# Kernel optimization log

Hardware: AMD Instinct MI355X
Metric: run time of the kernel (lower is better)

## Reference

```python
"""Hybrid diffusion / flow-matching backbone: DEPTH layers over latent tokens with an un-noised context prefix.

Inputs:  x (BATCH, SEQ, D_MODEL) latent tokens on a row-major grid of width GRID_W,
         c (BATCH, D_MODEL) conditioning vector, ctx (BATCH, CTX_LEN, D_MODEL) context tokens,
         c_ctx (D_MODEL,) learned conditioning vector for context tokens, plus per-layer weights.
Output:  (BATCH, SEQ, D_MODEL) latent stream after DEPTH layers.

Each layer (same weights for context and latent tokens, adaLN modulation from SiLU(c) or SiLU(c_ctx)):
  1. macaron half-step SwiGLU FFN (residual weight 1/2, adaLN gate)
  2. parallel token mixers on one normalised input through ONE combined input projection:
       A: grouped-query attention, QK-RMSNorm, 2-D axial rotary (latent only), 128-query block sweep
       B: differential attention (two softmax maps, learned lambda, per-head RMSNorm, (1-lambda_init))
       C: Fourier mixing: real part of 2-D DFT over (positions, group channels) per channel group
     each branch -> D_MODEL, merged by per-channel sigmoid gates (one per branch), one output projection
  3. macaron half-step SwiGLU FFN
Latent queries attend in one softmax to all latent keys plus all context keys; context queries attend
only to context keys; the Fourier mixer treats context and latent as separate sequences.
"""
import math
import jax, jax.numpy as jnp
from jax import lax

D_MODEL = 1024
BATCH = 2
SEQ = 8192
DEPTH = 2

GRID_W = 64
CTX_LEN = 256
HEAD_DIM = 64
A_HEADS = 8
A_KV_HEADS = 2
A_GROUP = A_HEADS // A_KV_HEADS
B_HEADS = 4
B_V_DIM = 2 * HEAD_DIM
C_GROUPS = 4
C_GROUP_DIM = 128
N_BRANCH = 3
BRANCH_W = 512
A_Q_W = A_HEADS * HEAD_DIM
A_KV_W = A_KV_HEADS * HEAD_DIM
B_QK_W = B_HEADS * 2 * HEAD_DIM
B_V_W = B_HEADS * B_V_DIM
C_W = C_GROUPS * C_GROUP_DIM
GATE_W = N_BRANCH * D_MODEL
IN_W = A_Q_W + 2 * A_KV_W + 2 * B_QK_W + B_V_W + C_W + GATE_W
D_FF = ((8 * D_MODEL // 3 + 127) // 128) * 128
N_MOD = 9
Q_BLOCK = 128
ROPE_THETA = 10000.0
EPS = 1e-6


def rmsnorm(x, g):
    xf = x.astype(jnp.float32)
    y = xf * lax.rsqrt(jnp.mean(xf * xf, axis=-1, keepdims=True) + EPS)
    return (y * g.astype(jnp.float32)).astype(x.dtype)


def modulate(x, shift, scale):
    return x * (1 + scale[:, None, :]) + shift[:, None, :]


def swiglu(x, wi, wo):
    g, u = jnp.split(x @ wi, 2, axis=-1)
    return (jax.nn.silu(g) * u) @ wo


def ffn_half(h, m, k, g_norm, wi, wo):
    hn = modulate(rmsnorm(h, g_norm), m[3 * k], m[3 * k + 1])
    return h + 0.5 * m[3 * k + 2][:, None, :] * swiglu(hn, wi, wo)


def axial_rope(n_tok):
    rows = n_tok // GRID_W
    row = jnp.repeat(jnp.arange(rows, dtype=jnp.float32), GRID_W)
    col = jnp.tile(jnp.arange(GRID_W, dtype=jnp.float32), rows)
    n_freq = HEAD_DIM // 4
    inv = jnp.power(ROPE_THETA, -jnp.arange(n_freq, dtype=jnp.float32) / n_freq)
    ang = jnp.concatenate([row[:, None] * inv, col[:, None] * inv], axis=-1)
    return jnp.cos(ang), jnp.sin(ang)


def apply_rope(x, cos, sin):
    shp = (1, x.shape[1]) + (1,) * (x.ndim - 3) + (x.shape[-1] // 2,)
    cs = cos.reshape(shp).astype(x.dtype)
    sn = sin.reshape(shp).astype(x.dtype)
    x1, x2 = jnp.split(x, 2, axis=-1)
    return jnp.concatenate([x1 * cs - x2 * sn, x1 * sn + x2 * cs], axis=-1)


def split_projection(z):
    sizes = (A_Q_W, A_KV_W, A_KV_W, B_QK_W, B_QK_W, B_V_W, C_W)
    idx = []
    o = 0
    for s in sizes:
        o += s
        idx.append(o)
    return jnp.split(z, idx, axis=-1)


def project_tokens(hn, w_in, qk_g, cos, sin):
    bn, n = hn.shape[:2]
    qa, ka, va, qb, kb, vb, uc, gl = split_projection(hn @ w_in)
    qa = rmsnorm(qa.reshape(bn, n, A_KV_HEADS, A_GROUP, HEAD_DIM), qk_g[0])
    ka = rmsnorm(ka.reshape(bn, n, A_KV_HEADS, HEAD_DIM), qk_g[1])
    va = va.reshape(bn, n, A_KV_HEADS, HEAD_DIM)
    qb = rmsnorm(qb.reshape(bn, n, B_HEADS, 2, HEAD_DIM), qk_g[2])
    kb = rmsnorm(kb.reshape(bn, n, B_HEADS, 2, HEAD_DIM), qk_g[3])
    vb = vb.reshape(bn, n, B_HEADS, B_V_DIM)
    if cos is not None:
        qa = apply_rope(qa, cos, sin)
        ka = apply_rope(ka, cos, sin)
        qb = apply_rope(qb, cos, sin)
        kb = apply_rope(kb, cos, sin)
    uc = uc.reshape(bn, n, C_GROUPS, C_GROUP_DIM)
    return qa, ka, va, qb, kb, vb, uc, gl


def gqa_attend(q, k, v):
    s = jnp.einsum('bqhgd,bkhd->bhgqk', q.astype(jnp.float32) * HEAD_DIM ** -0.5, k.astype(jnp.float32))
    p = jax.nn.softmax(s, axis=-1)
    return jnp.einsum('bhgqk,bkhd->bqhgd', p.astype(v.dtype), v)


def diff_attend(q, k, v, lam):
    s = jnp.einsum('bqhmd,bkhmd->bhmqk', q.astype(jnp.float32) * HEAD_DIM ** -0.5, k.astype(jnp.float32))
    p = jax.nn.softmax(s, axis=-1)
    p = p[:, :, 0] - lam * p[:, :, 1]
    return jnp.einsum('bhqk,bkhe->bqhe', p.astype(v.dtype), v)


def sweep_query_blocks(fn, q):
    bn, s = q.shape[:2]
    nb = s // Q_BLOCK
    blocks = jnp.moveaxis(q.reshape((bn, nb, Q_BLOCK) + q.shape[2:]), 1, 0)
    out = jnp.moveaxis(lax.map(fn, blocks), 0, 1)
    return out.reshape((bn, s) + out.shape[3:])


def diff_lambda(lp, lam_init):
    lpf = lp.astype(jnp.float32)
    return jnp.exp(jnp.sum(lpf[0] * lpf[1])) - jnp.exp(jnp.sum(lpf[2] * lpf[3])) + lam_init


def fourier_mix(u):
    f = jnp.fft.fft2(u.astype(jnp.float32), axes=(1, 3), norm='ortho')
    return jnp.real(f).astype(u.dtype)


def merge_branches(ya, yb, yc, gl, w_branch, w_out):
    bn, n = ya.shape[:2]
    br = jnp.stack([ya.reshape(bn, n, BRANCH_W), yb.reshape(bn, n, BRANCH_W), yc.reshape(bn, n, BRANCH_W)], axis=2)
    proj = jnp.einsum('bnie,ied->bnid', br, w_branch)
    gates = jax.nn.sigmoid(gl.reshape(bn, n, N_BRANCH, D_MODEL))
    return jnp.sum(gates * proj, axis=2) @ w_out


def setup_inputs(seed: int = 0) -> dict:
    key = jax.random.key(seed)
    ks = jax.random.split(key, 16)
    f32 = jnp.float32
    d = D_MODEL
    x = jax.random.normal(ks[0], (BATCH, SEQ, d), f32)
    c = jax.random.normal(ks[1], (BATCH, d), f32)
    ctx = jax.random.normal(ks[2], (BATCH, CTX_LEN, d), f32)
    c_ctx = jax.random.normal(ks[3], (d,), f32)
    w_ada = jax.random.normal(ks[4], (DEPTH, d, N_MOD * d), f32) * (0.5 * d ** -0.5)
    b_ada = jax.random.normal(ks[5], (DEPTH, N_MOD * d), f32) * 0.02
    norm_g = 1.0 + 0.05 * jax.random.normal(ks[6], (DEPTH, 3, d), f32)
    ffn_wi = jax.random.normal(ks[7], (DEPTH, 2, d, 2 * D_FF), f32) * d ** -0.5
    ffn_wo = jax.random.normal(ks[8], (DEPTH, 2, D_FF, d), f32) * D_FF ** -0.5
    w_in = jax.random.normal(ks[9], (DEPTH, d, IN_W), f32) * d ** -0.5
    qk_g = 1.0 + 0.05 * jax.random.normal(ks[10], (DEPTH, 4, HEAD_DIM), f32)
    diff_lam = 0.1 * jax.random.normal(ks[11], (DEPTH, 4, HEAD_DIM), f32)
    diff_subln_g = 1.0 + 0.05 * jax.random.normal(ks[12], (DEPTH, B_V_DIM), f32)
    w_branch = jax.random.normal(ks[13], (DEPTH, N_BRANCH, BRANCH_W, d), f32) * BRANCH_W ** -0.5
    w_out = jax.random.normal(ks[14], (DEPTH, d, d), f32) * d ** -0.5
    return {"x": x, "c": c, "ctx": ctx, "c_ctx": c_ctx, "w_ada": w_ada, "b_ada": b_ada,
            "norm_g": norm_g, "ffn_wi": ffn_wi, "ffn_wo": ffn_wo, "w_in": w_in, "qk_g": qk_g,
            "diff_lam": diff_lam, "diff_subln_g": diff_subln_g, "w_branch": w_branch, "w_out": w_out}


def reference(x, c, ctx, c_ctx, w_ada, b_ada, norm_g, ffn_wi, ffn_wo, w_in, qk_g,
              diff_lam, diff_subln_g, w_branch, w_out):
    cos, sin = axial_rope(x.shape[1])
    h, hc = x, ctx
    for l in range(DEPTH):
        last = l == DEPTH - 1
        ml = jnp.split(jax.nn.silu(c) @ w_ada[l] + b_ada[l], N_MOD, axis=-1)
        mc = jnp.split(jax.nn.silu(c_ctx)[None] @ w_ada[l] + b_ada[l], N_MOD, axis=-1)

        h = ffn_half(h, ml, 0, norm_g[l, 0], ffn_wi[l, 0], ffn_wo[l, 0])
        hc = ffn_half(hc, mc, 0, norm_g[l, 0], ffn_wi[l, 0], ffn_wo[l, 0])

        hn = modulate(rmsnorm(h, norm_g[l, 1]), ml[3], ml[4])
        hcn = modulate(rmsnorm(hc, norm_g[l, 1]), mc[3], mc[4])
        qa, ka, va, qb, kb, vb, uc, gl = project_tokens(hn, w_in[l], qk_g[l], cos, sin)
        qa_c, ka_c, va_c, qb_c, kb_c, vb_c, uc_c, gl_c = project_tokens(hcn, w_in[l], qk_g[l], None, None)
        lam_init = 0.8 - 0.6 * math.exp(-0.3 * l)
        lam = diff_lambda(diff_lam[l], lam_init)

        ka_all = jnp.concatenate([ka_c, ka], axis=1)
        va_all = jnp.concatenate([va_c, va], axis=1)
        kb_all = jnp.concatenate([kb_c, kb], axis=1)
        vb_all = jnp.concatenate([vb_c, vb], axis=1)
        ya = sweep_query_blocks(lambda qblk: gqa_attend(qblk, ka_all, va_all), qa)
        yb = sweep_query_blocks(lambda qblk: diff_attend(qblk, kb_all, vb_all, lam), qb)
        yb = rmsnorm(yb, diff_subln_g[l]) * (1.0 - lam_init)
        yc = fourier_mix(uc)
        h = h + ml[5][:, None, :] * merge_branches(ya, yb, yc, gl, w_branch[l], w_out[l])

        if not last:
            ya_c = gqa_attend(qa_c, ka_c, va_c)
            yb_c = rmsnorm(diff_attend(qb_c, kb_c, vb_c, lam), diff_subln_g[l]) * (1.0 - lam_init)
            yc_c = fourier_mix(uc_c)
            hc = hc + mc[5][:, None, :] * merge_branches(ya_c, yb_c, yc_c, gl_c, w_branch[l], w_out[l])

        h = ffn_half(h, ml, 2, norm_g[l, 2], ffn_wi[l, 1], ffn_wo[l, 1])
        if not last:
            hc = ffn_half(hc, mc, 2, norm_g[l, 2], ffn_wi[l, 1], ffn_wo[l, 1])
    return h
```

## Files before the change

kernel.hip:

```cpp
#include <hip/hip_runtime.h>
#include <hip/hip_cooperative_groups.h>
#include <hip/hip_bf16.h>
#include <cstdio>
#include <cstdint>
#include <cmath>
namespace cg = cooperative_groups;

#define LAS __attribute__((address_space(3)))
constexpr int LDS_BYTES = 147456, MISC_OFF = 131072 + 320, WTAB_OFF = MISC_OFF + 128;
__device__ __forceinline__ int lane_id() { int l; asm volatile("v_mbcnt_lo_u32_b32 %0, -1, 0\n\tv_mbcnt_hi_u32_b32 %0, -1, %0" : "=&v"(l)); return l; }
__device__ __forceinline__ unsigned hw_slot() { return (unsigned)__builtin_amdgcn_s_getreg((5 << 11) | 4) & 63u; }
__device__ __forceinline__ int my_tid() {
    extern __shared__ __attribute__((aligned(16))) unsigned char lds_raw[];
    const int w = ((volatile LAS int*)((LAS unsigned char*)lds_raw + WTAB_OFF))[hw_slot()];
    return __builtin_amdgcn_readfirstlane(w) * 64 + lane_id();
}

namespace pg8 {
#define PG8_LAS __attribute__((address_space(3)))
typedef unsigned short bf16_t;
typedef short bf16x8 __attribute__((ext_vector_type(8)));
typedef float f32x4 __attribute__((ext_vector_type(4)));
typedef unsigned u32x4 __attribute__((ext_vector_type(4)));
constexpr int BM = 256, BK = 64, HALF = 128, HTB = HALF * BK * 2  , STAGE_BYTES = 8 * HTB, NXCD = 8, WGM = 8;
// ... 296 lines not shown
    KRD(GL,1); GAPB(o[1]=__builtin_amdgcn_mfma_f32_32x32x16_bf16(PAF(1),VFR(5),o[1],0,0,0), C0,12); \
    KRD(GL,2); GAPB(o[0]=__builtin_amdgcn_mfma_f32_32x32x16_bf16(PAF(2),VFR(2),o[0],0,0,0), C1,0); \
    KRD(GL,3); GAPB(o[1]=__builtin_amdgcn_mfma_f32_32x32x16_bf16(PAF(2),VFR(6),o[1],0,0,0), C1,4); \
    GAPB(o[0]=__builtin_amdgcn_mfma_f32_32x32x16_bf16(PAF(3),VFR(3),o[0],0,0,0), C1,8); \
    GAPB(o[1]=__builtin_amdgcn_mfma_f32_32x32x16_bf16(PAF(3),VFR(7),o[1],0,0,0), C1,12); \
    }while(0)
  int t=1;
  #undef CMASK
  #define CMASK(P0,P1,t) do{}while(0)
  for(;t+5<NT;t+=2){
    STEP(pB0,pB1,pA0,pA1,t,true,true,true);     WAIT_BAR(2); RESC(); ROT();
    STEP(pA0,pA1,pB0,pB1,t+1,true,true,true);   WAIT_BAR(2); RESC(); ROT();
  }
  #undef CMASK
  #define CMASK(P0,P1,t) do{}while(0)
  #define ENDW(tt) do{ if((tt)+3<NT){WAIT_BAR(2);} else if((tt)+2<NT){WAIT_BAR(1);} else {WAIT_BAR(0);} }while(0)
  for(;t+1<NT;t+=2){
    STEP(pB0,pB1,pA0,pA1,t,(t+3<NT),(t+1<NT),(t+1<NT));       ENDW(t);   RESC(); ROT();
    STEP(pA0,pA1,pB0,pB1,t+1,(t+4<NT),(t+2<NT),(t+2<NT));     ENDW(t+1); RESC(); ROT();
  }
  STEP(pB0,pB1,pA0,pA1,NT-1,false,false,false); RESC();
  { float sacc=pB0[0]+pB0[1]; _Pragma("unroll") for(int r=2;r<16;++r)sacc+=pB0[r]; _Pragma("unroll") for(int r=0;r<16;++r)sacc+=pB1[r]; l_reg+=sacc;
    pw0=(u32x4){PKW(pB0,0),PKW(pB0,2),PKW(pB0,4),PKW(pB0,6)};pw1=(u32x4){PKW(pB0,8),PKW(pB0,10),PKW(pB0,12),PKW(pB0,14)};pw2=(u32x4){PKW(pB1,0),PKW(pB1,2),PKW(pB1,4),PKW(pB1,6)};pw3=(u32x4){PKW(pB1,8),PKW(pB1,10),PKW(pB1,12),PKW(pB1,14)};
    SBAR(); pv(o,vb0+sl_cur,PAF(0),PAF(1),PAF(2),PAF(3)); }
  #undef PKW
  #undef PAF
  #undef VFR
  #undef PIN
  #undef MX3
  #undef GAPA
  #undef GAPB
  #undef EX
  #undef VRD
  #undef KRD
  #undef STEP
  #undef ENDW
  {auto rr=__builtin_amdgcn_permlane32_swap(__float_as_uint(l_reg),__float_as_uint(l_reg),false,false);l_reg=__uint_as_float(rr[0])+__uint_as_float(rr[1]);}
  if(hi==0)wsf[32+r32]=l_reg;asm volatile("s_waitcnt lgkmcnt(0)":::"memory");
  float rli[16];
  #pragma unroll
  for(int r=0;r<16;++r)rli[r]=__builtin_amdgcn_rcpf(wsf[32+crow(r,hi)]);
  bf16*Ow=O0+(long)(wid*QBLK)*ldo;
  { bf16*stg=(bf16*)(shm+LDS_OST)+wid*2048;
    #pragma unroll
    for(int r=0;r<16;++r){const int orow=crow(r,hi);
      #pragma unroll
      for(int d0=0;d0<2;++d0)stg[orow*64+d0*32+r32]=__float2bfloat16(o[d0][r]*rli[r]);}
    asm volatile("s_waitcnt lgkmcnt(0)":::"memory");
    #pragma unroll
    for(int i=0;i<4;++i){const int row=i*8+(lane>>3),ch=lane&7; const u32x4 v=*(const u32x4*)(stg+row*64+ch*8); ATTN_STORE16(Ow+(long)row*ldo+ch*8,v);} }
  asm volatile("s_waitcnt lgkmcnt(0)\n\ts_barrier":::"memory");
  #undef DMA_K
  #undef DMA_V
  #undef CMASK
  #undef START
  #undef RESC
  #undef ROT
}
constexpr int ATTN_LDS_BYTES=LDS_BYTES;
#undef SBAR
#undef WAIT_BAR
}


constexpr int NWAVES = 8;
constexpr int DMODEL = 1024, NBATCH = 2, SEQL = 8192, CTXL = 256, RPB = SEQL + CTXL, MROWS = NBATCH * RPB, NLAYER = 2;
constexpr int DFF = 2816, NUP = 2 * DFF, INW = 5888, ZW = 5376, NMODV = 9, MODW = NMODV * DMODEL;
constexpr int ZQA = 0, ZKA = 512, ZVA = 640, ZQB = 768, ZKB = 1280, ZVB = 1792, ZGATE = 2304;
constexpr int TPB = RPB / 256;
constexpr float EPSN = 1e-6f;
constexpr int HN = 4096;

constexpr size_t MiB = 1u << 20, KiB = 1024;
constexpr size_t WS_CTL = 0, CTL_ZERO_BYTES = 64 * KiB;
constexpr size_t WS_MOD = 1 * MiB;
constexpr size_t WS_CAS256 = 1 * MiB + 512 * KiB;
constexpr size_t WS_HC = 2 * MiB;
constexpr size_t WS_WUP0 = 4 * MiB, WS_WDN0 = 15 * MiB, WS_WUP1 = 20 * MiB + 512 * KiB, WS_WDN1 = 31 * MiB + 512 * KiB;
constexpr size_t WS_WIN = 37 * MiB, WS_WC = 47 * MiB + 512 * KiB, WS_WBR = 48 * MiB + 512 * KiB, WS_WOUT = 51 * MiB + 512 * KiB;
constexpr size_t WS_HN = 54 * MiB;
constexpr size_t WS_Z = 87 * MiB;
constexpr size_t WS_T1T = 261 * MiB;
constexpr size_t WS_PART = WS_T1T;
constexpr size_t WS_T2 = 278 * MiB;
constexpr size_t WS_PQ = 295 * MiB;
constexpr size_t WS_CAS = 311 * MiB;
constexpr size_t WS_ROPE = 343 * MiB;
constexpr size_t WS_END = 345 * MiB;
static_assert(WS_Z + (size_t)MROWS * ZW * 2 <= WS_T1T && WS_HN + (size_t)MROWS * DMODEL * 2 <= WS_Z && WS_WOUT + 2 * MiB <= WS_HN, "ws map");
constexpr int CW_BAR = 4096;
constexpr int CW_Q = 1024;


#define GAS __attribute__((address_space(1)))
typedef unsigned short bf16;
typedef unsigned v4u __attribute__((ext_vector_type(4)));
typedef float f32x4 __attribute__((ext_vector_type(4)));
#define LDS_WAIT() asm volatile("s_waitcnt lgkmcnt(0)" ::: "memory")

__device__ __forceinline__ float bf2f(unsigned v) { return __uint_as_float(v << 16); }
__device__ __forceinline__ float bflo(unsigned w) { return __uint_as_float(w << 16); }
__device__ __forceinline__ float bfhi(unsigned w) { return __uint_as_float(w & 0xffff0000u); }
__device__ __forceinline__ unsigned pk2(float lo, float hi) { return pg8::cvt_pk_bf16(lo, hi); }
__device__ __forceinline__ float fexp(float x) { return __builtin_amdgcn_exp2f(x * 1.4426950408889634f); }
__device__ __forceinline__ float sigm(float x) { return __builtin_amdgcn_rcpf(1.0f + fexp(-x)); }
__device__ __forceinline__ float siluf(float x) { return x * sigm(x); }
__device__ __forceinline__ float shfl_xor(float v, int o) { return __builtin_bit_cast(float, __builtin_amdgcn_ds_bpermute((lane_id() ^ o) << 2, __builtin_bit_cast(int, v))); }
__device__ __forceinline__ float wave_sum(float v) {
#pragma unroll
    for (int o = 1; o < 64; o <<= 1) v += shfl_xor(v, o);
    return v;
}

namespace pg8 {
struct EpiStore {
    static constexpr bool PERM = true, AFTER_DRAIN = false;
    bf16_t* O; int ldc; int sig_from; int rbase, rmul;
    __device__ __forceinline__ void operator()(const f32x4 (&acc)[2][2][4][2], const Unit& u, int wr, int wc, int fr_, int fq_) const {
        (void)fr_; (void)fq_; const int ln_ = lane_id(); const int fr = ln_ & 15, fq = ln_ >> 4;
        const int row0 = u.pm * BM + wr * 64 + fr, col0 = u.pn * BM + wc * 32 + 8 * fq;
        const bool sg = (u.pn * BM) >= sig_from;
#pragma unroll
        for (int ai = 0; ai < 2; ++ai)
#pragma unroll
            for (int m = 0; m < 4; ++m) { const int row = row0 + ai * HALF + m * 16; bf16_t* rowp = O + (size_t)(rbase + row * rmul) * ldc + col0;
#pragma unroll
                for (int bj = 0; bj < 2; ++bj) { f32x4 v0 = acc[ai][bj][m][0], v1 = acc[ai][bj][m][1];
                    if (sg) { v0[0] = sigm(v0[0]); v0[1] = sigm(v0[1]); v0[2] = sigm(v0[2]); v0[3] = sigm(v0[3]); v1[0] = sigm(v1[0]); v1[1] = sigm(v1[1]); v1[2] = sigm(v1[2]); v1[3] = sigm(v1[3]); }
                    u32x4 w; w.x = cvt_pk_bf16(v0[0], v0[1]); w.y = cvt_pk_bf16(v0[2], v0[3]); w.z = cvt_pk_bf16(v1[0], v1[1]); w.w = cvt_pk_bf16(v1[2], v1[3]);
                    *(u32x4*)(rowp + bj * HALF) = w; } }
    }
};
struct EpiSwiGLU {
    static constexpr bool PERM = true, AFTER_DRAIN = false;
    bf16_t* H; int ldc;
    __device__ __forceinline__ void operator()(const f32x4 (&acc)[2][2][4][2], const Unit& u, int wr, int wc, int fr_, int fq_) const {
        (void)fr_; (void)fq_; const int ln_ = lane_id(); const int fr = ln_ & 15, fq = ln_ >> 4;
        const int row0 = u.pm * BM + wr * 64 + fr, col0 = u.pn * HALF + wc * 32 + 8 * fq;
#pragma unroll
        for (int ai = 0; ai < 2; ++ai)
#pragma unroll
            for (int m = 0; m < 4; ++m) { const int row = row0 + ai * HALF + m * 16; bf16_t* rowp = H + (size_t)row * ldc + col0;
                const f32x4 g0 = acc[ai][0][m][0], g1 = acc[ai][0][m][1], u0 = acc[ai][1][m][0], u1 = acc[ai][1][m][1];
                u32x4 w; w.x = cvt_pk_bf16(siluf(g0[0]) * u0[0], siluf(g0[1]) * u0[1]); w.y = cvt_pk_bf16(siluf(g0[2]) * u0[2], siluf(g0[3]) * u0[3]);
                w.z = cvt_pk_bf16(siluf(g1[0]) * u1[0], siluf(g1[1]) * u1[1]); w.w = cvt_pk_bf16(siluf(g1[2]) * u1[2], siluf(g1[3]) * u1[3]);
                *(u32x4*)rowp = w; }
    }
};
template <bool ATOMIC> struct EpiResidT {
    static constexpr bool PERM = false, AFTER_DRAIN = false;
    const float* base_lat; const float* base_ctx; float* out_lat; float* out_ctx; const float* gate; float scale;
    __device__ __forceinline__ void operator()(const f32x4 (&acc)[2][2][4][2], const Unit& u, int wr, int wc, int fr_, int fq_) const {
        (void)fr_; (void)fq_; const int ln_ = lane_id(); const int fr = ln_ & 15, fq = ln_ >> 4;
        const int b = u.pm / 33, w = u.pm % 33; const int set = (w == 0) ? 2 : b;
        const size_t toff = (w == 0) ? (size_t)b * 256 * 1024 : ((size_t)b * 8192 + (size_t)(w - 1) * 256) * 1024;
        const float* base = ((w == 0) ? base_ctx : base_lat) + toff; float* out = ((w == 0) ? out_ctx : out_lat) + toff;
        const int frr = fr;
        const int col0 = u.pn * BM + wc * 32 + 4 * fq; const float* gp = gate + set * 9216 + col0;
#pragma unroll
        for (int bj = 0; bj < 2; ++bj)
#pragma unroll
            for (int n = 0; n < 2; ++n) { const f32x4 gv = *(const f32x4*)(gp + bj * HALF + n * 16) * scale;
#pragma unroll
                for (int ai = 0; ai < 2; ++ai) {
#pragma unroll
                    for (int m = 0; m < 4; ++m) { const unsigned off = (unsigned)(ai * HALF + wr * 64 + m * 16 + frr) * 1024u + (unsigned)(col0 + bj * HALF + n * 16);
// ... 279 lines not shown
}
__device__ __forceinline__ void qk_rope(Frame& F, int l) {
    const int gw = F.bid * NWAVES + F.wave, NGW = F.G * NWAVES;
    const float* qg = F.qk_g + (size_t)l * 256;
    const float* ct = WSP(float, WS_ROPE); const float* st = ct + SEQL * 32;
    for (int row = gw; row < MROWS; row += NGW) {
        const int w = row % RPB; bf16* zr = WSP(bf16, WS_Z) + (size_t)row * ZW;
#pragma unroll
        for (int pass = 0; pass < 2; ++pass) {
            const int q = pass * 64 + F.lane; const bool act = q < 104; const int hv = act ? (q >> 2) : 0, c = q & 3;
            int col, gsel; bool isq;
            if (hv < 8) { col = ZQA + hv * 64; gsel = 0; isq = true; } else if (hv < 10) { col = ZKA + (hv - 8) * 64; gsel = 1; isq = false; }
            else if (hv < 18) { col = ZQB + (hv - 10) * 64; gsel = 2; isq = true; } else { col = ZKB + (hv - 18) * 64; gsel = 3; isq = false; }
            const v4u lo = *(const v4u*)(zr + col + 8 * c), hi = *(const v4u*)(zr + col + 32 + 8 * c);
            float x1[8], x2[8];
            x1[0] = bflo(lo.x); x1[1] = bfhi(lo.x); x1[2] = bflo(lo.y); x1[3] = bfhi(lo.y); x1[4] = bflo(lo.z); x1[5] = bfhi(lo.z); x1[6] = bflo(lo.w); x1[7] = bfhi(lo.w);
            x2[0] = bflo(hi.x); x2[1] = bfhi(hi.x); x2[2] = bflo(hi.y); x2[3] = bfhi(hi.y); x2[4] = bflo(hi.z); x2[5] = bfhi(hi.z); x2[6] = bflo(hi.w); x2[7] = bfhi(hi.w);
            float ss = 0.f;
#pragma unroll
            for (int e = 0; e < 8; ++e) ss += x1[e] * x1[e] + x2[e] * x2[e];
            ss += shfl_xor(ss, 1); ss += shfl_xor(ss, 2);
            const float rstd = 1.0f / sqrtf(ss * (1.0f / 64.0f) + EPSN);
            const float sc = isq ? attn_body::C2 : 1.0f;
            const f32x4 ga = *(const f32x4*)(qg + gsel * 64 + 8 * c), gb = *(const f32x4*)(qg + gsel * 64 + 8 * c + 4), gc = *(const f32x4*)(qg + gsel * 64 + 32 + 8 * c), gd = *(const f32x4*)(qg + gsel * 64 + 36 + 8 * c);
            f32x4 ca = {1.f, 1.f, 1.f, 1.f}, cb = ca, sa = {0.f, 0.f, 0.f, 0.f}, sb = sa;
            if (w >= CTXL) { const int s = w - CTXL; ca = *(const f32x4*)(ct + s * 32 + 8 * c); cb = *(const f32x4*)(ct + s * 32 + 8 * c + 4); sa = *(const f32x4*)(st + s * 32 + 8 * c); sb = *(const f32x4*)(st + s * 32 + 8 * c + 4); }
            float o1[8], o2[8];
#pragma unroll
            for (int e = 0; e < 8; ++e) { const float g1 = e < 4 ? ga[e & 3] : gb[e & 3], g2 = e < 4 ? gc[e & 3] : gd[e & 3], cs = e < 4 ? ca[e & 3] : cb[e & 3], sn = e < 4 ? sa[e & 3] : sb[e & 3];
                const float y1 = x1[e] * rstd * g1, y2 = x2[e] * rstd * g2; o1[e] = (y1 * cs - y2 * sn) * sc; o2[e] = (y1 * sn + y2 * cs) * sc; }
            if (act) { v4u a, b2; a.x = pk2(o1[0], o1[1]); a.y = pk2(o1[2], o1[3]); a.z = pk2(o1[4], o1[5]); a.w = pk2(o1[6], o1[7]);
                b2.x = pk2(o2[0], o2[1]); b2.y = pk2(o2[2], o2[3]); b2.z = pk2(o2[4], o2[5]); b2.w = pk2(o2[6], o2[7]);
                *(v4u*)(zr + col + 8 * c) = a; *(v4u*)(zr + col + 32 + 8 * c) = b2; }
        }
    }
}
__device__ __forceinline__ void make_pq(Frame& F) {
    const int t0 = F.bid * 512 + F.tid, NT_ = F.G * 512;
    const bf16* T1 = WSP(bf16, WS_T1T); bf16* PQ = WSP(bf16, WS_PQ);
    for (int it = t0; it < 2 * 512 * HN; it += NT_) {
        const int n = it & (HN - 1), col = (it >> 12) & 511, b = it >> 21;
        const bf16* xr = T1 + (size_t)col * MROWS + b * RPB + CTXL;
        const int nm = (HN - n) & (HN - 1);
        const float x0 = bf2f(xr[n]), x1 = bf2f(xr[n + HN]), y0 = bf2f(xr[nm]), y1 = bf2f(xr[nm + HN]);
        float sn, co, snm, com; sincospif((float)n * (1.0f / HN), &sn, &co); sincospif((float)nm * (1.0f / HN), &snm, &com);
        const float p = x0 + x1, q = (x0 - x1) * co + (y0 - y1) * snm;
        PQ[((size_t)(b * 2 + 0) * 512 + col) * HN + n] = (bf16)(pk2(p, 0.f) & 0xffffu);
        PQ[((size_t)(b * 2 + 1) * 512 + col) * HN + n] = (bf16)(pk2(q, 0.f) & 0xffffu);
    }
}
__device__ __forceinline__ void post_mix(Frame& F, int l) {
    const int gw = F.bid * NWAVES + F.wave, NGW = F.G * NWAVES;
    const float lam_init = 0.8f - 0.6f * expf(-0.3f * (float)l);
    const float* dl = F.diff_lam + (size_t)l * 256;
    const float s1 = wave_sum(dl[F.lane] * dl[64 + F.lane]), s2 = wave_sum(dl[128 + F.lane] * dl[192 + F.lane]);
    const float lam = expf(s1) - expf(s2) + lam_init;
    const float* sg = F.subln_g + (size_t)l * 128 + (F.lane & 15) * 8;
    float gsc[8];
#pragma unroll
    for (int e = 0; e < 8; ++e) gsc[e] = sg[e] * (1.0f - lam_init);
    const bf16* OB = WSP(bf16, WS_HN); const bf16* T2 = WSP(bf16, WS_T2); bf16* Z = WSP(bf16, WS_Z);
    for (int row = gw; row < MROWS; row += NGW) {
        const int b = row / RPB, w = row % RPB;
        {
            const v4u a = *(const v4u*)(OB + (size_t)row * 1024 + F.lane * 8), c2 = *(const v4u*)(OB + (size_t)row * 1024 + 512 + F.lane * 8);
            float d[8];
            d[0] = bflo(a.x) - lam * bflo(c2.x); d[1] = bfhi(a.x) - lam * bfhi(c2.x); d[2] = bflo(a.y) - lam * bflo(c2.y); d[3] = bfhi(a.y) - lam * bfhi(c2.y);
            d[4] = bflo(a.z) - lam * bflo(c2.z); d[5] = bfhi(a.z) - lam * bfhi(c2.z); d[6] = bflo(a.w) - lam * bflo(c2.w); d[7] = bfhi(a.w) - lam * bfhi(c2.w);
            float ss = 0.f;
#pragma unroll
            for (int e = 0; e < 8; ++e) ss += d[e] * d[e];
#pragma unroll
            for (int o = 1; o < 16; o <<= 1) ss += shfl_xor(ss, o);
            const float rstd = 1.0f / sqrtf(ss * (1.0f / 128.0f) + EPSN);
            v4u o; o.x = pk2(d[0] * rstd * gsc[0], d[1] * rstd * gsc[1]); o.y = pk2(d[2] * rstd * gsc[2], d[3] * rstd * gsc[3]);
            o.z = pk2(d[4] * rstd * gsc[4], d[5] * rstd * gsc[5]); o.w = pk2(d[6] * rstd * gsc[6], d[7] * rstd * gsc[7]);
            *(v4u*)(Z + (size_t)row * ZW + ZQB + F.lane * 8) = o;
        }
        {
            int mrow; float sc;
            if (w < CTXL) { mrow = b * RPB + ((CTXL - w) & (CTXL - 1)); sc = 0.5f * 0.005524271728019903f; }
            else { const int s = w - CTXL; mrow = b * RPB + CTXL + ((SEQL - s) & (SEQL - 1)); sc = 1.0f / 2048.0f; }
            const int g = F.lane >> 4, j0 = (F.lane & 15) * 8;
            const bf16* rk = T2 + (size_t)row * 512 + g * 128; const v4u mv = *(const v4u*)(T2 + (size_t)mrow * 512 + g * 128 + j0);
            float r[8];
#pragma unroll
            for (int e = 0; e < 8; ++e) r[e] = bf2f(rk[(128 - (j0 + e)) & 127]);
            v4u o; o.x = pk2((r[0] + bflo(mv.x)) * sc, (r[1] + bfhi(mv.x)) * sc); o.y = pk2((r[2] + bflo(mv.y)) * sc, (r[3] + bfhi(mv.y)) * sc);
            o.z = pk2((r[4] + bflo(mv.z)) * sc, (r[5] + bfhi(mv.z)) * sc); o.w = pk2((r[6] + bflo(mv.w)) * sc, (r[7] + bfhi(mv.w)) * sc);
            *(v4u*)(Z + (size_t)row * ZW + ZKB + F.lane * 8) = o;
        }
    }
}
template <bool PROBE> __device__ __forceinline__ void mixer_phase(Frame& F, int l) {
    constexpr int NHL = 128, NHC = 4, NAL = NBATCH * 24 * 32, NAC = NBATCH * 24;
    const int TOTAL = PROBE ? NHL + NBATCH * 16 * 32 : ((l == NLAYER - 1) ? NHL + NAL : NHL + NAL + NHC + NAC);
    unsigned* qctr = F.ctl + CW_Q + 64 * l + (PROBE ? 32 : 0);
    bf16* Z = WSP(bf16, WS_Z);
    for (;;) {
        if (F.tid == 0) F.MISC[0] = __hip_atomic_fetch_add(qctr, 1u, __ATOMIC_RELAXED, __HIP_MEMORY_SCOPE_AGENT);
        __syncthreads();
        const int it = (int)F.MISC[0];
        __syncthreads();
        if (it >= TOTAL) break;
        if (it < NHL) {
            const int b = it >> 6, r = it & 63, par = r >> 5, r2 = r & 31;
            pg8::Gemm g{WSP(bf16, WS_CAS), WSP(bf16, WS_PQ) + (size_t)(b * 2 + par) * 512 * HN, HN, 512, HN, HN, HN};
            pg8::OneUnit S{r2 >> 1, r2 & 1};
            pg8::EpiStore E{WSP(bf16, WS_T2), 512, 1 << 30, b * RPB + CTXL + par, 2};
            pg8::gemm_phase<pg8::EpiStore, pg8::OneUnit, true, true, HN, HN, HN>(F.lds, g, S, E);
        } else if (it >= NHL + NAL && it < NHL + NAL + NHC) {
            const int r = it - NHL - NAL, b = r >> 1;
            pg8::Gemm g{WSP(bf16, WS_CAS256), WSP(bf16, WS_T1T) + (size_t)b * RPB, 256, 512, 256, 256, MROWS};
            pg8::OneUnit S{0, r & 1};
            pg8::EpiStore E{WSP(bf16, WS_T2), 512, 1 << 30, b * RPB, 1};
            pg8::gemm_phase<pg8::EpiStore, pg8::OneUnit, true, true, 256, 256, MROWS>(F.lds, g, S, E);
        } else {
            int r = it - NHL, b, hu, qrow, nt;
            if (PROBE) { const int qb = r & 31; r >>= 5; hu = 8 + (r & 15); b = r >> 4; qrow = b * RPB + CTXL + qb * 256; nt = RPB / 64; }
            else if (r < NAL) { const int qb = r & 31; r >>= 5; hu = r % 24; b = r / 24; qrow = b * RPB + CTXL + qb * 256; nt = RPB / 64; }
            else { r -= NAL + NHC; hu = r % 24; b = r / 24; qrow = b * RPB; nt = CTXL / 64; }
            const bf16 *Qp, *Kp, *Vp; bf16* Op; int po;
            if (hu < 8) { Qp = Z + ZQA + hu * 64; Kp = Z + ZKA + (hu >> 2) * 64; Vp = Z + ZVA + (hu >> 2) * 64; Op = Z + ZQA + hu * 64; po = ZW; }
            else { const int j = hu - 8, h = j >> 2, mm = (j >> 1) & 1, vh = j & 1; Qp = Z + ZQB + (h * 2 + mm) * 64; Kp = Z + ZKB + (h * 2 + mm) * 64; Vp = Z + ZVB + h * 128 + vh * 64;
                   Op = WSP(bf16, WS_HN) + mm * 512 + h * 128 + vh * 64; po = 1024; }
            const size_t kv0 = (size_t)b * RPB;
            attn_body::attn_unit<8>((const attn_body::bf16*)(Qp + (size_t)qrow * ZW), ZW, (const attn_body::bf16*)(Kp + kv0 * ZW), ZW, (const attn_body::bf16*)(Vp + kv0 * ZW), ZW,
                                    (attn_body::bf16*)(Op + (size_t)qrow * po), po, nt, (char*)F.lds);
        }
    }
}

#ifndef MK_PER_PHASE
#define MK_PER_PHASE 0
#endif
constexpr int NPHASE = 1 + 13 * NLAYER;
struct Args { const float* in[15]; float* out; unsigned char* ws; int ph_lo, ph_hi; };
__device__ __forceinline__ void load_frame(Frame& F) {
    const __attribute__((address_space(4))) Args* a = (const __attribute__((address_space(4))) Args*)__builtin_amdgcn_kernarg_segment_ptr();
    asm volatile("" : "+s"(a));
    extern __shared__ __attribute__((aligned(16))) unsigned char lds_raw[];
    F.lds = (LAS unsigned char*)lds_raw; F.MISC = (volatile LAS unsigned*)(F.lds + MISC_OFF);
    int t = my_tid(); asm volatile("" : "+v"(t));
    F.tid = t; F.lane = t & 63; F.wave = __builtin_amdgcn_readfirstlane(t >> 6); F.G = gridDim.x; F.bid = blockIdx.x;
    F.x = a->in[0]; F.c = a->in[1]; F.ctx = a->in[2]; F.cctx = a->in[3]; F.w_ada = a->in[4]; F.b_ada = a->in[5]; F.norm_g = a->in[6]; F.ffn_wi = a->in[7];
    F.ffn_wo = a->in[8]; F.w_in = a->in[9]; F.qk_g = a->in[10]; F.diff_lam = a->in[11]; F.subln_g = a->in[12]; F.w_branch = a->in[13]; F.w_out = a->in[14];
    F.out = a->out; F.ws = a->ws; F.ctl = (unsigned*)(a->ws + WS_CTL);
}
#ifndef MK_MASK
#define MK_MASK 0xffffffffu
#endif
#define EN(j) (((MK_MASK) >> (j)) & 1u)
#ifndef MK_DUP
#define MK_DUP 0
#endif
#define DUP(b) for (int rep_ = 0; rep_ < (((MK_DUP) >> (b)) & 1) + 1; ++rep_)
__device__ __forceinline__ void seam_barrier() {
    const __attribute__((address_space(4))) Args* a = (const __attribute__((address_space(4))) Args*)__builtin_amdgcn_kernarg_segment_ptr();
    asm volatile("" : "+s"(a));
    extern __shared__ __attribute__((aligned(16))) unsigned char lds_raw[];
    XcdBarrier b; b.bar = (unsigned*)(a->ws + WS_CTL) + CW_BAR; b.x = xb_xcc_id(); b.st = (volatile LAS unsigned*)((LAS unsigned char*)lds_raw + MISC_OFF) + 8;
    xcd_barrier(b);
}
#define LF() Frame F; load_frame(F); float* hlat = F.out; float* hctx = WSP(float, WS_HC); const float* modl = WSP(float, WS_MOD) + (size_t)l * 3 * MODW; const float* ng = F.norm_g + (size_t)l * 3 * 1024; \
    const float* slat = (l == 0) ? F.x : hlat; const float* sctx = (l == 0) ? F.ctx : hctx; (void)hlat; (void)hctx; (void)modl; (void)ng; (void)slat; (void)sctx
__global__ void __launch_bounds__(NWAVES * 64, 2) mk_fwd(Args args) {
    cg::grid_group grid = cg::this_grid();
    const int lo = args.ph_lo, hi = args.ph_hi;
    {
        extern __shared__ __attribute__((aligned(16))) unsigned char lds_raw[];
        volatile LAS unsigned* misc = (volatile LAS unsigned*)((LAS unsigned char*)lds_raw + MISC_OFF);
        const int t0 = threadIdx.x;
        if (t0 < 32) misc[t0] = 0u;
        if ((t0 & 63) == 0) ((volatile LAS int*)((LAS unsigned char*)lds_raw + WTAB_OFF))[hw_slot()] = t0 >> 6;
        __syncthreads();
        if (hi - lo > 1) (void)xcd_barrier_post((unsigned*)(args.ws + WS_CTL) + CW_BAR, misc + 8);
    }
#define IN(k) (lo <= (k) && (k) < hi)
    if (lo < 0) grid.sync();
#define SEAM(k) do { if (IN(k) && IN((k) + 1)) { seam_barrier(); } } while (0)
    if (EN(0) && IN(0)) { const int l = 0; LF(); DUP(4) { make_mod(F); convert_weights(F, 0); make_cas(F); make_rope(F); } }
    SEAM(0);
    for (int l = 0; l < NLAYER; ++l) {
        const int p0 = 1 + 13 * l;
        if (EN(1) && IN(p0 + 0)) { LF(); if (l > 0) DUP(4) convert_weights(F, l); norm_mod(F, slat, sctx, ng, modl, 0, hctx, (l == 0) ? nullptr : WSP(float, WS_PART), DFF / 256); }
        SEAM(p0 + 0);
        if (EN(2) && IN(p0 + 1)) { LF(); pg8::Gemm g{WSP(bf16, WS_HN), WSP(bf16, WS_WUP0), MROWS, NUP, 1024, 1024, 1024}; pg8::StaticOrder S; S.init(MROWS, NUP, F.G, F.bid);
            pg8::EpiSwiGLU E{WSP(bf16, WS_Z), DFF}; DUP(1) pg8::gemm_phase<pg8::EpiSwiGLU, pg8::StaticOrder, true, true, 1024, 1024, 1024>(F.lds, g, S, E); }
        SEAM(p0 + 1);
        if (EN(3) && IN(p0 + 2)) { LF();
            { pg8::Gemm g{WSP(bf16, WS_Z), WSP(bf16, WS_WDN0), MROWS, 1024, DFF, DFF, DFF}; pg8::LatOrder S; S.init(1024, F.G, F.bid);
              pg8::EpiResid E{slat, sctx, hlat, hctx, modl + 2 * 1024, 0.5f}; for (int rep_ = 0; rep_ < ((((MK_DUP) >> 7) & 1) && l == 0 ? 4 : 1); ++rep_) pg8::gemm_phase<pg8::EpiResid, pg8::LatOrder, true, true, DFF, DFF, DFF>(F.lds, g, S, E); }
            { pg8::Gemm g{WSP(bf16, WS_Z), WSP(bf16, WS_WDN0), MROWS, 1024, 256, DFF, DFF}; pg8::CtxSplit S{F.G, F.G - 1 - F.bid, DFF / 256};
              pg8::EpiResidA E{WSP(float, WS_PART), modl + 2 * MODW + 2 * 1024, 0.5f}; pg8::gemm_phase<pg8::EpiResidA, pg8::CtxSplit, true, true, 256, DFF, DFF>(F.lds, g, S, E); } }
        SEAM(p0 + 2);
        if (EN(4) && IN(p0 + 3)) { LF(); norm_mod(F, hlat, hctx, ng + 1024, modl, 3, hctx, WSP(float, WS_PART), DFF / 256); }
        SEAM(p0 + 3);
        if (EN(5) && IN(p0 + 4)) { LF();
            { pg8::Gemm g{WSP(bf16, WS_HN), WSP(bf16, WS_WIN), MROWS, ZW, 1024, 1024, 1024}; pg8::StaticOrder S; S.init(MROWS, ZW, F.G, F.bid);
              pg8::EpiStore E{WSP(bf16, WS_Z), ZW, ZGATE, 0, 1}; DUP(5) pg8::gemm_phase<pg8::EpiStore, pg8::StaticOrder, true, true, 1024, 1024, 1024>(F.lds, g, S, E); }
            { pg8::Gemm g{WSP(bf16, WS_WC), WSP(bf16, WS_HN), 512, MROWS, 1024, 1024, 1024}; pg8::StaticOrder S; S.init(512, MROWS, F.G, F.G - 1 - F.bid);
              pg8::EpiStore E{WSP(bf16, WS_T1T), MROWS, 1 << 30, 0, 1}; DUP(5) pg8::gemm_phase<pg8::EpiStore, pg8::StaticOrder, true, true, 1024, 1024, 1024>(F.lds, g, S, E); }
        }
        SEAM(p0 + 4);
        if (EN(6) && IN(p0 + 5)) { LF(); qk_rope(F, l); make_pq(F); }
        SEAM(p0 + 5);
        if (EN(7) && IN(p0 + 6)) { LF(); mixer_phase<false>(F, l); if ((MK_DUP) & 8) mixer_phase<true>(F, l); }
        SEAM(p0 + 6);
        if (EN(8) && IN(p0 + 7)) { LF(); post_mix(F, l); }
        SEAM(p0 + 7);
        if (EN(9) && IN(p0 + 8)) { LF(); pg8::Gemm g{WSP(bf16, WS_Z), WSP(bf16, WS_WBR), MROWS, 3072, 512, ZW, 512}; pg8::MergeOrder S{F.G, F.bid, l == NLAYER - 1};
            pg8::EpiMerge E{WSP(bf16, WS_Z), WSP(bf16, WS_HN)}; DUP(6) pg8::gemm_phase<pg8::EpiMerge, pg8::MergeOrder, true, true, 512, ZW, 512>(F.lds, g, S, E); }
        SEAM(p0 + 8);
        if (EN(10) && IN(p0 + 9)) { LF();
            { pg8::Gemm g{WSP(bf16, WS_HN), WSP(bf16, WS_WOUT), MROWS, 1024, 1024, 1024, 1024}; pg8::LatOrder S; S.init(1024, F.G, F.bid);
              pg8::EpiResid E{hlat, hctx, hlat, hctx, modl + 5 * 1024, 1.0f}; pg8::gemm_phase<pg8::EpiResid, pg8::LatOrder, true, true, 1024, 1024, 1024>(F.lds, g, S, E); }
            if (l < NLAYER - 1) { pg8::Gemm g{WSP(bf16, WS_HN), WSP(bf16, WS_WOUT), MROWS, 1024, 256, 1024, 1024}; pg8::CtxSplit S{F.G, F.G - 1 - F.bid, 4};
              pg8::EpiResidA E{WSP(float, WS_PART), modl + 2 * MODW + 5 * 1024, 1.0f}; pg8::gemm_phase<pg8::EpiResidA, pg8::CtxSplit, true, true, 256, 1024, 1024>(F.lds, g, S, E); } }
        SEAM(p0 + 9);
        if (EN(11) && IN(p0 + 10)) { LF(); norm_mod(F, hlat, hctx, ng + 2048, modl, 6, (l == 0) ? hctx : nullptr, (l == 0) ? WSP(float, WS_PART) : nullptr, 4); }
        SEAM(p0 + 10);
        if (EN(12) && IN(p0 + 11)) { LF(); pg8::Gemm g{WSP(bf16, WS_HN), WSP(bf16, WS_WUP1), MROWS, NUP, 1024, 1024, 1024}; pg8::StaticOrder S; S.init(MROWS, NUP, F.G, F.bid);
            pg8::EpiSwiGLU E{WSP(bf16, WS_Z), DFF}; DUP(1) pg8::gemm_phase<pg8::EpiSwiGLU, pg8::StaticOrder, true, true, 1024, 1024, 1024>(F.lds, g, S, E); }
        SEAM(p0 + 11);
        if (EN(13) && IN(p0 + 12)) { LF();
            { pg8::Gemm g{WSP(bf16, WS_Z), WSP(bf16, WS_WDN1), MROWS, 1024, DFF, DFF, DFF}; pg8::LatOrder S; S.init(1024, F.G, F.bid);
              pg8::EpiResid E{hlat, hctx, hlat, hctx, modl + 8 * 1024, 0.5f}; pg8::gemm_phase<pg8::EpiResid, pg8::LatOrder, true, true, DFF, DFF, DFF>(F.lds, g, S, E); }
            if (l < NLAYER - 1) { pg8::Gemm g{WSP(bf16, WS_Z), WSP(bf16, WS_WDN1), MROWS, 1024, 256, DFF, DFF}; pg8::CtxSplit S{F.G, F.G - 1 - F.bid, DFF / 256};
              pg8::EpiResidA E{WSP(float, WS_PART), modl + 2 * MODW + 8 * 1024, 0.5f}; pg8::gemm_phase<pg8::EpiResidA, pg8::CtxSplit, true, true, 256, DFF, DFF>(F.lds, g, S, E); } }
        SEAM(p0 + 12);
    }
#undef IN
#undef SEAM
}

extern "C" void kernel_launch(void* const* d_in, const int* in_sizes, int n_in, void* d_out, int out_size, void* d_ws, size_t ws_size, hipStream_t stream) {
    static int grid = 0;
    if (grid == 0) {
        if (n_in != 15 || ws_size < WS_END) { fprintf(stderr, "kernel_launch: need 15 inputs and >= %zu bytes of workspace; got n_in %d, ws %zu\n", (size_t)WS_END, n_in, ws_size); grid = -1; return; }
        int dev = 0, cus = 0, per_cu = 0;
        if (hipGetDevice(&dev) != hipSuccess || hipDeviceGetAttribute(&cus, hipDeviceAttributeMultiprocessorCount, dev) != hipSuccess) { grid = -1; return; }
        if (hipFuncSetAttribute((const void*)mk_fwd, hipFuncAttributeMaxDynamicSharedMemorySize, LDS_BYTES) != hipSuccess) { fprintf(stderr, "kernel_launch: hipFuncSetAttribute failed\n"); grid = -1; return; }
        if (hipOccupancyMaxActiveBlocksPerMultiprocessor(&per_cu, (const void*)mk_fwd, NWAVES * 64, LDS_BYTES) != hipSuccess || per_cu < 1) { fprintf(stderr, "kernel_launch: occupancy query says %d\n", per_cu); per_cu = 1; }
        (void)hipGetLastError();
        grid = cus * per_cu;
    }
    if (grid < 0) return;
    (void)hipMemsetAsync((char*)d_ws + WS_CTL, 0, CTL_ZERO_BYTES, stream);
    Args a{};
    for (int i = 0; i < 15; ++i) a.in[i] = (const float*)d_in[i];
    a.out = (float*)d_out; a.ws = (unsigned char*)d_ws;
#if MK_PER_PHASE
    for (int p = 0; p < NPHASE; ++p) { a.ph_lo = p; a.ph_hi = p + 1; hipLaunchKernelGGL(mk_fwd, dim3(grid), dim3(NWAVES * 64), LDS_BYTES, stream, a); }
#else
    a.ph_lo = 0; a.ph_hi = NPHASE;
    void* kargs[] = {&a};
    hipError_t e = hipLaunchCooperativeKernel((const void*)mk_fwd, dim3(grid), dim3(NWAVES * 64), kargs, LDS_BYTES, stream);
    if (e != hipSuccess) fprintf(stderr, "kernel_launch: cooperative launch failed: %s (grid %d)\n", hipGetErrorString(e), grid);
#endif
}
```

Measured before the change: 4.617 ms.

## Split latent Hartley GEMM along K and move context Hartley out of mixer queue

The latent Fourier-mix GEMM (K=4096) is split into two K-halves, each written to its own buffer (T2 and a second buffer aliased onto T1T). The post-mix consumer sums both partials for latent rows. The goal is more, shorter work items in the dynamic mixer queue, which should cut tail imbalance against the attention items. The small context Hartley GEMMs move into the earlier rope/pq phase, and the probe variant is removed. The cost is extra partial-buffer traffic and an added read in post-mix. Reusing T1T as the second buffer is only safe if nothing still reads T1T during the mixer phase.

```diff
diff --git a/kernel.hip b/kernel.hip
--- a/kernel.hip
+++ b/kernel.hip
@@ -402,6 +402,7 @@
 constexpr size_t WS_Z = 87 * MiB;
 constexpr size_t WS_T1T = 261 * MiB;
 constexpr size_t WS_PART = WS_T1T;
+constexpr size_t WS_T2B = WS_T1T;
 constexpr size_t WS_T2 = 278 * MiB;
 constexpr size_t WS_PQ = 295 * MiB;
 constexpr size_t WS_CAS = 311 * MiB;
@@ -847,20 +848,32 @@
             if (w < CTXL) { mrow = b * RPB + ((CTXL - w) & (CTXL - 1)); sc = 0.5f * 0.005524271728019903f; }
             else { const int s = w - CTXL; mrow = b * RPB + CTXL + ((SEQL - s) & (SEQL - 1)); sc = 1.0f / 2048.0f; }
             const int g = F.lane >> 4, j0 = (F.lane & 15) * 8;
-            const bf16* rk = T2 + (size_t)row * 512 + g * 128; const v4u mv = *(const v4u*)(T2 + (size_t)mrow * 512 + g * 128 + j0);
-            float r[8];
+            const bf16* rk = T2 + (size_t)row * 512 + g * 128; v4u mv = *(const v4u*)(T2 + (size_t)mrow * 512 + g * 128 + j0);
+            float r[8], mm_[8];
 #pragma unroll
             for (int e = 0; e < 8; ++e) r[e] = bf2f(rk[(128 - (j0 + e)) & 127]);
-            v4u o; o.x = pk2((r[0] + bflo(mv.x)) * sc, (r[1] + bfhi(mv.x)) * sc); o.y = pk2((r[2] + bflo(mv.y)) * sc, (r[3] + bfhi(mv.y)) * sc);
-            o.z = pk2((r[4] + bflo(mv.z)) * sc, (r[5] + bfhi(mv.z)) * sc); o.w = pk2((r[6] + bflo(mv.w)) * sc, (r[7] + bfhi(mv.w)) * sc);
+            mm_[0] = bflo(mv.x); mm_[1] = bfhi(mv.x); mm_[2] = bflo(mv.y); mm_[3] = bfhi(mv.y); mm_[4] = bflo(mv.z); mm_[5] = bfhi(mv.z); mm_[6] = bflo(mv.w); mm_[7] = bfhi(mv.w);
+            if (w >= CTXL) { const bf16* T2B = WSP(bf16, WS_T2B); const bf16* rk2 = T2B + (size_t)row * 512 + g * 128; mv = *(const v4u*)(T2B + (size_t)mrow * 512 + g * 128 + j0);
+#pragma unroll
+                for (int e = 0; e < 8; ++e) r[e] += bf2f(rk2[(128 - (j0 + e)) & 127]);
+                mm_[0] += bflo(mv.x); mm_[1] += bfhi(mv.x); mm_[2] += bflo(mv.y); mm_[3] += bfhi(mv.y); mm_[4] += bflo(mv.z); mm_[5] += bfhi(mv.z); mm_[6] += bflo(mv.w); mm_[7] += bfhi(mv.w); }
+            v4u o; o.x = pk2((r[0] + mm_[0]) * sc, (r[1] + mm_[1]) * sc); o.y = pk2((r[2] + mm_[2]) * sc, (r[3] + mm_[3]) * sc);
+            o.z = pk2((r[4] + mm_[4]) * sc, (r[5] + mm_[5]) * sc); o.w = pk2((r[6] + mm_[6]) * sc, (r[7] + mm_[7]) * sc);
             *(v4u*)(Z + (size_t)row * ZW + ZKB + F.lane * 8) = o;
         }
     }
 }
-template <bool PROBE> __device__ __forceinline__ void mixer_phase(Frame& F, int l) {
-    constexpr int NHL = 128, NHC = 4, NAL = NBATCH * 24 * 32, NAC = NBATCH * 24;
-    const int TOTAL = PROBE ? NHL + NBATCH * 16 * 32 : ((l == NLAYER - 1) ? NHL + NAL : NHL + NAL + NHC + NAC);
-    unsigned* qctr = F.ctl + CW_Q + 64 * l + (PROBE ? 32 : 0);
+__device__ __forceinline__ void hartley_ctx(Frame& F) {
+    for (int r = F.bid; r < 4; r += F.G) { const int b = r >> 1;
+        pg8::Gemm g{WSP(bf16, WS_CAS256), WSP(bf16, WS_T1T) + (size_t)b * RPB, 256, 512, 256, 256, MROWS};
+        pg8::OneUnit S{0, r & 1};
+        pg8::EpiStore E{WSP(bf16, WS_T2), 512, 1 << 30, b * RPB, 1};
+        pg8::gemm_phase<pg8::EpiStore, pg8::OneUnit, true, true, 256, 256, MROWS>(F.lds, g, S, E); }
+}
+__device__ __forceinline__ void mixer_phase(Frame& F, int l) {
+    constexpr int NAL = NBATCH * 24 * 32, NHL = 256, NAC = NBATCH * 24;
+    const int TOTAL = (l == NLAYER - 1) ? NAL + NHL : NAL + NHL + NAC;
+    unsigned* qctr = F.ctl + CW_Q + 64 * l;
     bf16* Z = WSP(bf16, WS_Z);
     for (;;) {
         if (F.tid == 0) F.MISC[0] = __hip_atomic_fetch_add(qctr, 1u, __ATOMIC_RELAXED, __HIP_MEMORY_SCOPE_AGENT);
@@ -868,23 +881,16 @@
         const int it = (int)F.MISC[0];
         __syncthreads();
         if (it >= TOTAL) break;
-        if (it < NHL) {
-            const int b = it >> 6, r = it & 63, par = r >> 5, r2 = r & 31;
-            pg8::Gemm g{WSP(bf16, WS_CAS), WSP(bf16, WS_PQ) + (size_t)(b * 2 + par) * 512 * HN, HN, 512, HN, HN, HN};
+        if (it >= NAL && it < NAL + NHL) {
+            int r = it - NAL; const int kh = r & 1; r >>= 1; const int b = r >> 6, r6 = r & 63, par = r6 >> 5, r2 = r6 & 31;
+            pg8::Gemm g{WSP(bf16, WS_CAS) + kh * (HN / 2), WSP(bf16, WS_PQ) + (size_t)(b * 2 + par) * 512 * HN + kh * (HN / 2), HN, 512, HN / 2, HN, HN};
             pg8::OneUnit S{r2 >> 1, r2 & 1};
-            pg8::EpiStore E{WSP(bf16, WS_T2), 512, 1 << 30, b * RPB + CTXL + par, 2};
-            pg8::gemm_phase<pg8::EpiStore, pg8::OneUnit, true, true, HN, HN, HN>(F.lds, g, S, E);
-        } else if (it >= NHL + NAL && it < NHL + NAL + NHC) {
-            const int r = it - NHL - NAL, b = r >> 1;
-            pg8::Gemm g{WSP(bf16, WS_CAS256), WSP(bf16, WS_T1T) + (size_t)b * RPB, 256, 512, 256, 256, MROWS};
-            pg8::OneUnit S{0, r & 1};
-            pg8::EpiStore E{WSP(bf16, WS_T2), 512, 1 << 30, b * RPB, 1};
-            pg8::gemm_phase<pg8::EpiStore, pg8::OneUnit, true, true, 256, 256, MROWS>(F.lds, g, S, E);
+            pg8::EpiStore E{WSP(bf16, kh ? WS_T2B : WS_T2), 512, 1 << 30, b * RPB + CTXL + par, 2};
+            pg8::gemm_phase<pg8::EpiStore, pg8::OneUnit, true, true, HN / 2, HN, HN>(F.lds, g, S, E);
         } else {
-            int r = it - NHL, b, hu, qrow, nt;
-            if (PROBE) { const int qb = r & 31; r >>= 5; hu = 8 + (r & 15); b = r >> 4; qrow = b * RPB + CTXL + qb * 256; nt = RPB / 64; }
-            else if (r < NAL) { const int qb = r & 31; r >>= 5; hu = r % 24; b = r / 24; qrow = b * RPB + CTXL + qb * 256; nt = RPB / 64; }
-            else { r -= NAL + NHC; hu = r % 24; b = r / 24; qrow = b * RPB; nt = CTXL / 64; }
+            int r = it, b, hu, qrow, nt;
+            if (r < NAL) { const int qb = r & 31; r >>= 5; hu = r % 24; b = r / 24; qrow = b * RPB + CTXL + qb * 256; nt = RPB / 64; }
+            else { r -= NAL + NHL; hu = r % 24; b = r / 24; qrow = b * RPB; nt = CTXL / 64; }
             const bf16 *Qp, *Kp, *Vp; bf16* Op; int po;
             if (hu < 8) { Qp = Z + ZQA + hu * 64; Kp = Z + ZKA + (hu >> 2) * 64; Vp = Z + ZVA + (hu >> 2) * 64; Op = Z + ZQA + hu * 64; po = ZW; }
             else { const int j = hu - 8, h = j >> 2, mm = (j >> 1) & 1, vh = j & 1; Qp = Z + ZQB + (h * 2 + mm) * 64; Kp = Z + ZKB + (h * 2 + mm) * 64; Vp = Z + ZVB + h * 128 + vh * 64;
@@ -968,9 +974,9 @@
               pg8::EpiStore E{WSP(bf16, WS_T1T), MROWS, 1 << 30, 0, 1}; DUP(5) pg8::gemm_phase<pg8::EpiStore, pg8::StaticOrder, true, true, 1024, 1024, 1024>(F.lds, g, S, E); }
         }
         SEAM(p0 + 4);
-        if (EN(6) && IN(p0 + 5)) { LF(); qk_rope(F, l); make_pq(F); }
+        if (EN(6) && IN(p0 + 5)) { LF(); qk_rope(F, l); make_pq(F); if (l < NLAYER - 1) hartley_ctx(F); }
         SEAM(p0 + 5);
-        if (EN(7) && IN(p0 + 6)) { LF(); mixer_phase<false>(F, l); if ((MK_DUP) & 8) mixer_phase<true>(F, l); }
+        if (EN(7) && IN(p0 + 6)) { LF(); mixer_phase(F, l); }
         SEAM(p0 + 6);
         if (EN(8) && IN(p0 + 7)) { LF(); post_mix(F, l); }
         SEAM(p0 + 7);
```

Result: no change. 4.617 ms (-0.0%).
